# Performance work log

Hardware: AMD Instinct MI355X
Metric: run time of the kernel (lower is better)

The kernel has to match this reference:

```python
"""Hybrid parallel-head-group backbone for a diffusion / flow-matching generator over latent tokens.

Each layer is a single adaLN-modulated mixer sub-layer (Hymba-style parallel head groups):
  pre-RMSNorm -> adaLN shift/scale -> ONE combined input projection whose columns are split into
  [GQA q | k | v | pooling channels | Fourier channels | SiLU gate (full mixing width)] ->
  three token mixers in parallel (A: GQA with per-head q/k RMSNorm and 2-D axial rotary, swept in
  128-query blocks; B: multi-scale centred mean-pooling minus identity; C: 2-D DFT real part) ->
  concat over head groups * SiLU(gate) -> ONE output projection -> adaLN gate -> residual add.
Context tokens are an un-noised prefix run through the same weights, modulated by c_ctx, reading only
context; latent queries attend in one softmax to all latent keys plus all context keys.

Inputs:  x (BATCH, SEQ, D_MODEL), c (BATCH, D_MODEL), ctx (BATCH, CTX_LEN, D_MODEL), c_ctx (D_MODEL,),
         per-layer parameters stacked along a leading DEPTH axis, final_norm_g (D_MODEL,).
Output:  latent stream (BATCH, SEQ, D_MODEL).
"""
import jax, jax.numpy as jnp
from jax import lax

D_MODEL = 2048
BATCH = 8
SEQ = 2048
DEPTH = 2

CTX_LEN = 256
GRID_W = 64
D_MIX = D_MODEL
HEAD_DIM = 128
ATTN_W = D_MIX // 2
N_HEADS = ATTN_W // HEAD_DIM
N_KV_HEADS = 2
GQA_GROUP = N_HEADS // N_KV_HEADS
KV_W = N_KV_HEADS * HEAD_DIM
POOL_W = D_MIX // 4
POOL_WINDOWS = (2, 4, 8, 16)
POOL_GROUPS = len(POOL_WINDOWS)
POOL_GC = POOL_W // POOL_GROUPS
FOURIER_W = D_MIX - ATTN_W - POOL_W
FOURIER_GROUPS = 4
FOURIER_GC = FOURIER_W // FOURIER_GROUPS
OFF_Q = 0
OFF_K = OFF_Q + ATTN_W
OFF_V = OFF_K + KV_W
OFF_POOL = OFF_V + KV_W
OFF_FOURIER = OFF_POOL + POOL_W
OFF_GATE = OFF_FOURIER + FOURIER_W
IN_W = OFF_GATE + D_MIX
Q_BLOCK = 128
ROPE_THETA = 10000.0
AXIS_ROT = HEAD_DIM // 2
EPS = 1e-6


def rmsnorm(x, g):
    xf = x.astype(jnp.float32)
    y = xf * lax.rsqrt(jnp.mean(xf * xf, axis=-1, keepdims=True) + EPS)
    return (y * g.astype(jnp.float32)).astype(x.dtype)


def axial_rope_tables(n):
    """cos/sin of shape (n, 2, AXIS_ROT//2): axis 0 = row angles, axis 1 = column angles."""
    rows_count = n // GRID_W
    row = jnp.broadcast_to(jnp.arange(rows_count, dtype=jnp.float32)[:, None], (rows_count, GRID_W)).reshape(-1)
    col = jnp.broadcast_to(jnp.arange(GRID_W, dtype=jnp.float32)[None, :], (rows_count, GRID_W)).reshape(-1)
    inv = ROPE_THETA ** (-jnp.arange(0, AXIS_ROT, 2, dtype=jnp.float32) / AXIS_ROT)
    ang = jnp.stack([row[:, None] * inv, col[:, None] * inv], axis=1)
    return jnp.cos(ang), jnp.sin(ang)


def apply_axial_rope(x, cos, sin):
    """x (B, N, H, HEAD_DIM); first 64 dims rotate by row, last 64 by column (rotate-half per axis)."""
    B, N, H, _ = x.shape
    xr = x.astype(jnp.float32).reshape(B, N, H, 2, 2, AXIS_ROT // 2)
    x1, x2 = xr[..., 0, :], xr[..., 1, :]
    c = cos[None, :, None]
    s = sin[None, :, None]
    out = jnp.stack([x1 * c - x2 * s, x2 * c + x1 * s], axis=-2)
    return out.reshape(B, N, H, HEAD_DIM).astype(x.dtype)


def attend(qg, keys, vals):
    """qg (B, Q, KV, G, HD); keys/vals (B, S, KV, HD) -> (B, Q, KV, G, HD). Softmax in float32."""
    s = jnp.einsum('bqkgd,bskd->bkgqs', qg, keys, preferred_element_type=jnp.float32) * (HEAD_DIM ** -0.5)
    p = jax.nn.softmax(s, axis=-1).astype(vals.dtype)
    return jnp.einsum('bkgqs,bskd->bqkgd', p, vals)


def latent_attention(q, k, v, kc, vc):
    """Latent queries attend to [context keys ; latent keys] in one softmax, in 128-query blocks."""
    B, N = q.shape[:2]
    keys = jnp.concatenate([kc, k], axis=1)
    vals = jnp.concatenate([vc, v], axis=1)
    nb = N // Q_BLOCK
    qb = q.reshape(B, nb, Q_BLOCK, N_KV_HEADS, GQA_GROUP, HEAD_DIM).transpose(1, 0, 2, 3, 4, 5)
    o = lax.map(lambda qi: attend(qi, keys, vals), qb)
    return o.transpose(1, 0, 2, 3, 4, 5).reshape(B, N, ATTN_W)


def context_attention(qc, kc, vc):
    """Context queries attend to context keys only (no positions)."""
    B, C = qc.shape[:2]
    qg = qc.reshape(B, C, N_KV_HEADS, GQA_GROUP, HEAD_DIM)
    return attend(qg, kc, vc).reshape(B, C, ATTN_W)


def multiscale_pool(u, pool_w, pool_scale):
    """u (B, N, POOL_W): 4 channel groups, centred mean over windows 2/4/8/16 (cumulative-sum form,
    padding excluded from the count) minus the token, per-group linear map, per-channel scale."""
    B, N, _ = u.shape
    uf = u.astype(jnp.float32).reshape(B, N, POOL_GROUPS, POOL_GC)
    cs = jnp.concatenate([jnp.zeros((B, 1, POOL_GROUPS, POOL_GC), jnp.float32), jnp.cumsum(uf, axis=1)], axis=1)
    t = jnp.arange(N, dtype=jnp.int32)
    outs = []
    for gi, win in enumerate(POOL_WINDOWS):
        lo = jnp.clip(t - win // 2, 0, N - 1)
        hi = jnp.clip(t + (win - win // 2) - 1, 0, N - 1)
        cnt = (hi - lo + 1).astype(jnp.float32)
        csg = cs[:, :, gi]
        win_sum = jnp.take(csg, hi + 1, axis=1) - jnp.take(csg, lo, axis=1)
        outs.append(win_sum / cnt[None, :, None] - uf[:, :, gi])
    pooled = jnp.stack(outs, axis=2).astype(u.dtype)
    y = jnp.einsum('bngc,gcd->bngd', pooled, pool_w).reshape(B, N, POOL_W)
    return y * pool_scale


def fourier_mix(u, fourier_w):
    """u (B, N, FOURIER_W): per channel group, real part of the orthonormal 2-D DFT over
    (positions, group channels), then a per-group linear map."""
    B, N, _ = u.shape
    uf = u.astype(jnp.float32).reshape(B, N, FOURIER_GROUPS, FOURIER_GC)
    f = jnp.fft.fft2(uf, axes=(1, 3), norm='ortho').real.astype(u.dtype)
    return jnp.einsum('bngc,gcd->bngd', f, fourier_w).reshape(B, N, FOURIER_W)


def split_proj(p):
    return (p[..., OFF_Q:OFF_K], p[..., OFF_K:OFF_V], p[..., OFF_V:OFF_POOL],
            p[..., OFF_POOL:OFF_FOURIER], p[..., OFF_FOURIER:OFF_GATE], p[..., OFF_GATE:])


def merge_branches(att, u_pool, u_four, g, pool_w, pool_scale, fourier_w, w_out):
    mixed = jnp.concatenate([att, multiscale_pool(u_pool, pool_w, pool_scale), fourier_mix(u_four, fourier_w)], axis=-1)
    return (mixed * jax.nn.silu(g)) @ w_out


def setup_inputs(seed: int = 0) -> dict:
    key = jax.random.key(seed)
    ks = jax.random.split(key, 20)
    f32 = jnp.float32
    nrm = lambda k, shape: jax.random.normal(k, shape, f32)
    return {
        "x": nrm(ks[0], (BATCH, SEQ, D_MODEL)),
        "c": nrm(ks[1], (BATCH, D_MODEL)),
        "ctx": nrm(ks[2], (BATCH, CTX_LEN, D_MODEL)),
        "c_ctx": nrm(ks[3], (D_MODEL,)),
        "ada_w": nrm(ks[4], (DEPTH, D_MODEL, 3 * D_MODEL)) * (0.5 * D_MODEL ** -0.5),
        "ada_b": nrm(ks[5], (DEPTH, 3 * D_MODEL)) * 0.01,
        "norm_g": 1.0 + 0.02 * nrm(ks[6], (DEPTH, D_MODEL)),
        "w_in": nrm(ks[7], (DEPTH, D_MODEL, IN_W)) * (D_MODEL ** -0.5),
        "q_norm_g": 1.0 + 0.02 * nrm(ks[8], (DEPTH, HEAD_DIM)),
        "k_norm_g": 1.0 + 0.02 * nrm(ks[9], (DEPTH, HEAD_DIM)),
        "pool_w": nrm(ks[10], (DEPTH, POOL_GROUPS, POOL_GC, POOL_GC)) * (POOL_GC ** -0.5),
        "pool_scale": 1.0 + 0.02 * nrm(ks[11], (DEPTH, POOL_W)),
        "fourier_w": nrm(ks[12], (DEPTH, FOURIER_GROUPS, FOURIER_GC, FOURIER_GC)) * (FOURIER_GC ** -0.5),
        "w_out": nrm(ks[13], (DEPTH, D_MIX, D_MODEL)) * (D_MIX ** -0.5),
        "final_norm_g": 1.0 + 0.02 * nrm(ks[14], (D_MODEL,)),
    }


def reference(x, c, ctx, c_ctx, ada_w, ada_b, norm_g, w_in, q_norm_g, k_norm_g,
              pool_w, pool_scale, fourier_w, w_out, final_norm_g):
    B, N, _ = x.shape
    C = ctx.shape[1]
    cos, sin = axial_rope_tables(N)
    xc = ctx
    for l in range(DEPTH):
        last = l == DEPTH - 1
        shift, scale, gate = jnp.split(jax.nn.silu(c) @ ada_w[l] + ada_b[l], 3, axis=-1)
        shift_c, scale_c, gate_c = jnp.split(jax.nn.silu(c_ctx) @ ada_w[l] + ada_b[l], 3, axis=-1)
        h = rmsnorm(x, norm_g[l]) * (1.0 + scale[:, None]) + shift[:, None]
        hc = rmsnorm(xc, norm_g[l]) * (1.0 + scale_c) + shift_c

        if last:
            pkv = hc @ w_in[l][:, OFF_K:OFF_POOL]
            kc, vc = pkv[..., :KV_W], pkv[..., KV_W:]
        else:
            qc, kc, vc, upc, ufc, gc = split_proj(hc @ w_in[l])
        kc = rmsnorm(kc.reshape(B, C, N_KV_HEADS, HEAD_DIM), k_norm_g[l])
        vc = vc.reshape(B, C, N_KV_HEADS, HEAD_DIM)

        q, k, v, up, uf, g = split_proj(h @ w_in[l])
        q = apply_axial_rope(rmsnorm(q.reshape(B, N, N_HEADS, HEAD_DIM), q_norm_g[l]), cos, sin)
        k = apply_axial_rope(rmsnorm(k.reshape(B, N, N_KV_HEADS, HEAD_DIM), k_norm_g[l]), cos, sin)
        v = v.reshape(B, N, N_KV_HEADS, HEAD_DIM)
        att = latent_attention(q, k, v, kc, vc)
        out = merge_branches(att, up, uf, g, pool_w[l], pool_scale[l], fourier_w[l], w_out[l])
        x_new = x + gate[:, None] * out

        if not last:
            qc = rmsnorm(qc.reshape(B, C, N_HEADS, HEAD_DIM), q_norm_g[l])
            attc = context_attention(qc, kc, vc)
            outc = merge_branches(attc, upc, ufc, gc, pool_w[l], pool_scale[l], fourier_w[l], w_out[l])
            xc = xc + gate_c * outc
        x = x_new
    return rmsnorm(x, final_norm_g)
```

## Files before the change

### kernel.hip

```cpp
#include <hip/hip_runtime.h>
#include <hip/hip_cooperative_groups.h>
#include <hip/hip_bf16.h>
#include <cstdio>
#include <cstdint>
namespace cg = cooperative_groups;

#ifndef MK_MULTI
#define MK_MULTI 0
#endif

constexpr int DM = 2048, NB = 8, SEQ = 2048, CTXL = 256, DEPTH = 2;
constexpr int ML = NB * SEQ, MC = NB * CTXL, MT = ML + MC, SKV = SEQ + CTXL;
constexpr int INW = 4608, OFFP = 1536, OFFF = 2048, OFFG = 2560;
constexpr float EPS = 1e-6f;
constexpr int NWAVES = 8, NTHR = 512;

constexpr size_t MiB = 1u << 20;
constexpr size_t WS_CTL = 0;
constexpr size_t WS_MODP = 1 * MiB;
constexpr size_t WS_MOD = 16 * MiB;
constexpr size_t WS_ROPE = 16 * MiB + 512 * 1024;
constexpr size_t WS_MFOLD = 17 * MiB;
constexpr size_t WS_WINT = 18 * MiB;
constexpr size_t WS_WFT = 50 * MiB;
constexpr size_t WS_WOUTT = 58 * MiB;
constexpr size_t WS_DFTL = 74 * MiB;
constexpr size_t WS_DFTC = 90 * MiB;
constexpr size_t WS_H = 91 * MiB;
constexpr size_t WS_QB = 163 * MiB;
constexpr size_t WS_KRAW = 199 * MiB;
constexpr size_t WS_KB = 208 * MiB;
constexpr size_t WS_VB = 217 * MiB;
constexpr size_t WS_UPW = 226 * MiB;
constexpr size_t WS_SG = 244 * MiB;
constexpr size_t WS_ABT = 316 * MiB;
constexpr size_t WS_ABTC = 348 * MiB;
constexpr size_t WS_XC1 = 352 * MiB;
constexpr size_t WS_END = 368 * MiB;

constexpr int RING_BYTES = 131072;
constexpr int OST_OFF = 66 * 1024;
constexpr int LDS_BYTES = 136 * 1024;

#define LAS __attribute__((address_space(3)))
typedef unsigned short bf16_t;
typedef short bf16x8 __attribute__((ext_vector_type(8)));
typedef float f32x4 __attribute__((ext_vector_type(4)));
typedef float f32x16 __attribute__((ext_vector_type(16)));
typedef short s16x4 __attribute__((ext_vector_type(4)));
typedef unsigned u32x4 __attribute__((ext_vector_type(4)));
typedef unsigned u32x2 __attribute__((ext_vector_type(2)));

__device__ __forceinline__ int opaque_tid() { int t = threadIdx.x; asm volatile("" : "+v"(t)); return t; }
template <class T> __device__ __forceinline__ T* opaque_ptr(T* p) { int z = 0; asm volatile("" : "+s"(z)); return p + z; }
__device__ __forceinline__ unsigned f2bf(float f) { unsigned u = __builtin_bit_cast(unsigned, f); return (u + 0x7fffu + ((u >> 16) & 1u)) >> 16; }
typedef float f32x2_t __attribute__((ext_vector_type(2))); typedef __bf16 bf16x2_t __attribute__((ext_vector_type(2)));
// ... 8 lines not shown
    for (int o = 1; o < 64; o <<= 1) v += __shfl_xor(v, o);
    return v;
}
__device__ __forceinline__ int kvrow(int grow) {
    if (grow < ML) return (grow >> 11) * SKV + CTXL + (grow & 2047);
    const int rc = grow - ML; return (rc >> 8) * SKV + (rc & 255);
}

namespace pg8 {
constexpr int BM = 256, BK = 64, HALF = 128, HTB = HALF * BK * 2, NXCD = 8, WGM = 8;
__host__ __device__ __forceinline__ int lds_byte(int r, int c) { const int st = (r >> 4) * 2 + (c >> 5), rr = r & 15, cc = c & 31, ob = rr * 64 + cc * 2; return st * 1024 + (ob ^ (((ob >> 9) & 1) << 5)); }
__host__ __device__ __forceinline__ void stage_rc(int b, int& R, int& C) { const int st = b / 1024, sb = b % 1024, swz = sb ^ (((sb >> 9) & 1) << 5); R = (st >> 1) * 16 + swz / 64; C = (st & 1) * 32 + (swz % 64) / 2; }
__host__ __device__ __forceinline__ int perm32(int rho) { const int n = rho >> 4, i = rho & 15; return 8 * (i >> 2) + 4 * n + (i & 3); }

struct Unit { int pm, pn, z; };
struct Gemm { const bf16_t* A; const bf16_t* Bt; int lda, ldb, K; long zA, zB; };

struct StaticOrder {
    int nM, nN, nMN, nwg, G, c;
    __device__ void init(int nM_, int nN_, int nZ_, int G_, int c_) { nM = nM_; nN = nN_; nMN = nM_ * nN_; nwg = nMN * nZ_; G = G_; c = c_; }
    __device__ bool next(int i, Unit& u) const {
        const long L = (long)i * G + c; if (L >= nwg) return false;
        int wgid = (int)L; { const int q = nwg / NXCD, r = nwg % NXCD, xcd = wgid % NXCD, off = wgid / NXCD; wgid = (xcd < r ? xcd * (q + 1) : r * (q + 1) + (xcd - r) * q) + off; }
        u.z = wgid / nMN; wgid -= u.z * nMN;
        const int nig = WGM * nN, gid = wgid / nig, fm = gid * WGM, gsz = (nM - fm) < WGM ? (nM - fm) : WGM;
        u.pm = fm + ((wgid % nig) % gsz); u.pn = (wgid % nig) / gsz; return true;
    }
};

template <class Epi>
__device__ __forceinline__ void gemm_phase(LAS unsigned char* lds, const Gemm g, const StaticOrder& S, const Epi& E) {
    const int tid = opaque_tid(), wid = __builtin_amdgcn_readfirstlane(tid >> 6), lane = tid & 63, wr = wid >> 2, wc = wid & 3, fr = lane & 15, fq = lane >> 4;
    const int K = g.K, nt = K / BK;
    unsigned voffA[2], voffB[2];
#pragma unroll
    for (int i = 0; i < 2; ++i) { int R, C; stage_rc(tid * 16 + i * 8192, R, C); const int Rb = Epi::PERM ? ((R & ~31) + perm32(R & 31)) : R;
        voffA[i] = (unsigned)(R * g.lda + C) * 2u; voffB[i] = (unsigned)(Rb * g.ldb + C) * 2u; }
    const size_t kstep = (size_t)(BK * 2);
    const size_t hstepA = (size_t)HALF * g.lda * 2, hstepB = (size_t)HALF * g.ldb * 2;
    const unsigned ldsw = (unsigned)wid * 1024u;
    const int aoff = lds_byte(wr * 64 + fr, fq * 8), boff = lds_byte(wc * 32 + fr, fq * 8);
#define PG8_SA(b, h) (((b) * 2 + (h)) * HTB)
#define PG8_SB(b, h) ((4 + (b) * 2 + (h)) * HTB)
#define PG8_STAGE(bufoff, gbase, voff) do { _Pragma("unroll") for (int _i = 0; _i < 2; ++_i) \
        __builtin_amdgcn_global_load_lds((const unsigned*)((const char*)(gbase) + (voff)[_i]), (LAS unsigned*)(lds + (bufoff) + ldsw + _i * 8192), 16, 0, 0); } while (0)
#define PG8_LDA(dst, b, h) do { _Pragma("unroll") for (int m = 0; m < 4; ++m) _Pragma("unroll") for (int k = 0; k < 2; ++k) dst[m][k] = *(const LAS bf16x8*)(lds + PG8_SA(b, h) + aoff + m * 2048 + k * 1024); } while (0)
#define PG8_LDB(dst, b, h) do { _Pragma("unroll") for (int n = 0; n < 2; ++n) _Pragma("unroll") for (int k = 0; k < 2; ++k) dst[n][k] = *(const LAS bf16x8*)(lds + PG8_SB(b, h) + boff + n * 2048 + k * 1024); } while (0)
#define PG8_MMA(ai, bj, At, Bt) do { __builtin_amdgcn_s_setprio(1); _Pragma("unroll") for (int m = 0; m < 4; ++m) _Pragma("unroll") for (int n = 0; n < 2; ++n) _Pragma("unroll") for (int k = 0; k < 2; ++k) \
        acc[ai][bj][m][n] = __builtin_amdgcn_mfma_f32_16x16x32_bf16(Bt[n][k], At[m][k], acc[ai][bj][m][n], 0, 0, 0); __builtin_amdgcn_s_setprio(0); } while (0)
#define PG8_WAIT_V(n) asm volatile("s_waitcnt vmcnt(" #n ")" ::: "memory")
#define PG8_WAIT_L(n) asm volatile("s_waitcnt lgkmcnt(" #n ")" ::: "memory")
#define PG8_BAR __builtin_amdgcn_s_barrier()
#define PG8_SCHED __builtin_amdgcn_sched_barrier(0)
    Unit cur, nxt; int ui = 0;
    if (!S.next(0, cur)) return;
    f32x4 acc[2][2][4][2];
#pragma unroll
    for (int a = 0; a < 2; ++a)
#pragma unroll
        for (int b = 0; b < 2; ++b)
#pragma unroll
            for (int m = 0; m < 4; ++m)
#pragma unroll
                for (int n = 0; n < 2; ++n) acc[a][b][m][n] = (f32x4){0.f, 0.f, 0.f, 0.f};
    bf16x8 At[4][2], B0[2][2], B1[2][2];
    const char* cA = (const char*)g.A + ((size_t)cur.z * g.zA + (size_t)cur.pm * BM * g.lda) * 2;
    const char* cB = (const char*)g.Bt + ((size_t)cur.z * g.zB + (size_t)cur.pn * BM * g.ldb) * 2;
    PG8_STAGE(PG8_SB(0, 0), cB, voffB); PG8_STAGE(PG8_SB(0, 1), cB + hstepB, voffB); PG8_STAGE(PG8_SA(0, 0), cA, voffA); PG8_STAGE(PG8_SA(0, 1), cA + hstepA, voffA);
    if (wr == 1) PG8_BAR;
    PG8_WAIT_V(2); PG8_BAR;
    PG8_STAGE(PG8_SB(1, 0), cB + kstep, voffB); PG8_STAGE(PG8_SA(1, 0), cA + kstep, voffA); PG8_STAGE(PG8_SB(1, 1), cB + hstepB + kstep, voffB);
    PG8_WAIT_V(6); PG8_BAR;
    for (;;) {
        const bool has_next = S.next(ui + 1, nxt);
        const char* nA = has_next ? (const char*)g.A + ((size_t)nxt.z * g.zA + (size_t)nxt.pm * BM * g.lda) * 2 : cA;
        const char* nB = has_next ? (const char*)g.Bt + ((size_t)nxt.z * g.zB + (size_t)nxt.pn * BM * g.ldb) * 2 : cB;
        for (int t = 0; t < nt; t += 2) {
            const bool last = (t == nt - 2);
            const char* a1 = cA + (size_t)(t + 1) * kstep;
            const char* a2 = last ? nA : cA + (size_t)(t + 2) * kstep; const char* b2 = last ? nB : cB + (size_t)(t + 2) * kstep;
            const char* a3 = a2 + kstep; const char* b3 = b2 + kstep;
            PG8_LDB(B0, 0, 0); PG8_LDB(B1, 0, 1); PG8_SCHED; PG8_LDA(At, 0, 0); PG8_STAGE(PG8_SA(1, 1), a1 + hstepA, voffA);
            PG8_WAIT_V(8); PG8_WAIT_L(0); PG8_BAR; PG8_MMA(0, 0, At, B0); PG8_MMA(0, 1, At, B1); PG8_BAR; PG8_SCHED;
            PG8_LDA(At, 0, 1); PG8_STAGE(PG8_SB(0, 0), b2, voffB); PG8_STAGE(PG8_SB(0, 1), b2 + hstepB, voffB); PG8_STAGE(PG8_SA(0, 0), a2, voffA);
            PG8_WAIT_V(8); PG8_WAIT_L(0); PG8_BAR; PG8_MMA(1, 0, At, B0); PG8_MMA(1, 1, At, B1); PG8_BAR; PG8_SCHED;
            PG8_LDB(B0, 1, 0); PG8_LDB(B1, 1, 1); PG8_SCHED; PG8_LDA(At, 1, 0); PG8_STAGE(PG8_SA(0, 1), a2 + hstepA, voffA);
            PG8_WAIT_V(8); PG8_WAIT_L(0); PG8_BAR; PG8_MMA(0, 0, At, B0); PG8_MMA(0, 1, At, B1); PG8_BAR; PG8_SCHED;
            PG8_LDA(At, 1, 1); PG8_STAGE(PG8_SB(1, 0), b3, voffB); PG8_STAGE(PG8_SB(1, 1), b3 + hstepB, voffB); PG8_STAGE(PG8_SA(1, 0), a3, voffA);
            PG8_WAIT_V(8); PG8_WAIT_L(0); PG8_BAR; PG8_MMA(1, 0, At, B0); PG8_MMA(1, 1, At, B1); PG8_BAR; PG8_SCHED;
        }
        if (wr == 0) PG8_BAR;
// ... 84 lines not shown
            u32x4 sg[4][2];
#pragma unroll
            for (int m = 0; m < 4; ++m)
#pragma unroll
                for (int bj = 0; bj < 2; ++bj) sg[m][bj] = *(const u32x4*)(SG + (size_t)(row0 + ai * 128 + m * 16) * 2048 + col0 + bj * 128);
#pragma unroll
            for (int m = 0; m < 4; ++m) {
                const size_t off = (size_t)(row0 + ai * 128 + m * 16) * 2048 + col0;
#pragma unroll
                for (int bj = 0; bj < 2; ++bj) { const f32x4 v0 = acc[ai][bj][m][0] * norm, v1 = acc[ai][bj][m][1] * norm;
                    const u32x4 s = sg[m][bj];
                    u32x4 w; w.x = cvt_pk_bf16(v0[0] * bf_lo(s.x), v0[1] * bf_hi(s.x)); w.y = cvt_pk_bf16(v0[2] * bf_lo(s.y), v0[3] * bf_hi(s.y));
                    w.z = cvt_pk_bf16(v1[0] * bf_lo(s.z), v1[1] * bf_hi(s.z)); w.w = cvt_pk_bf16(v1[2] * bf_lo(s.w), v1[3] * bf_hi(s.w));
                    *(u32x4*)(MIX + off + bj * 128) = w; } }
            asm volatile("" ::: "memory");
        }
    }
};
struct EpiOut {
    static constexpr bool PERM = false;
    const float* xsrc; const float* csrc; float* xdst; float* cdst; const float* mod;
    __device__ __forceinline__ void operator()(AccRef acc, const pg8::Unit& u, int wr, int wc, int fr, int fq) const {
        const int rowt = u.pm * 256; const bool lat = rowt < ML;
        const int modrow = lat ? (rowt >> 11) : 8;
        const float* src = lat ? xsrc + (size_t)rowt * 2048 : csrc + (size_t)(rowt - ML) * 2048;
        float* dst = lat ? xdst + (size_t)rowt * 2048 : cdst + (size_t)(rowt - ML) * 2048;
        const int col0 = u.pn * 256 + wc * 32 + 4 * fq;
        f32x4 gv[2][2];
#pragma unroll
        for (int bj = 0; bj < 2; ++bj)
// ... 136 lines not shown
    const u32x4 s = *(const u32x4*)(Gb + off);
    u32x4 w; w.x = pk2(bf_lo(v.x) * bf_lo(s.x), bf_hi(v.x) * bf_hi(s.x)); w.y = pk2(bf_lo(v.y) * bf_lo(s.y), bf_hi(v.y) * bf_hi(s.y));
    w.z = pk2(bf_lo(v.z) * bf_lo(s.z), bf_hi(v.z) * bf_hi(s.z)); w.w = pk2(bf_lo(v.w) * bf_lo(s.w), bf_hi(v.w) * bf_hi(s.w));
    *(u32x4*)(Mb + off) = w; }
  asm volatile("s_waitcnt lgkmcnt(0)" ::: "memory");
  __syncthreads();
#undef SLOAD
#undef SWRITE
#undef SWAIT
#undef RESC
}
#undef KSWZ
#undef SBAR
}

struct Args {
    const float *x, *c, *ctx, *c_ctx, *ada_w, *ada_b, *norm_g, *w_in, *q_norm_g, *k_norm_g, *pool_w, *pool_scale, *fourier_w, *w_out, *final_norm_g;
    float* out; unsigned char* ws; int ph_lo, ph_hi;
};

__device__ __forceinline__ void transpose_item(const float* W, int ldw, int col0, int ncols, bf16_t* WT, int dst_row0, LAS float* scr, int item, int lane) {
    const int nblk = ncols / 32, kb = item / nblk, nb = item % nblk, k0 = 64 * kb, n0 = 32 * nb;
#pragma unroll 8
    for (int i = 0; i < 32; ++i) { const int kk = 2 * i + (lane >> 5); scr[kk * 33 + (lane & 31)] = W[(size_t)(k0 + kk) * ldw + col0 + n0 + (lane & 31)]; }
    asm volatile("s_waitcnt lgkmcnt(0)" ::: "memory");
    const int cidx = lane & 7;
#pragma unroll
    for (int j = 0; j < 4; ++j) { const int n = (lane >> 3) + 8 * j; const LAS float* s = scr + (8 * cidx) * 33 + n;
        u32x4 o; o.x = pk2(s[0 * 33], s[1 * 33]); o.y = pk2(s[2 * 33], s[3 * 33]); o.z = pk2(s[4 * 33], s[5 * 33]); o.w = pk2(s[6 * 33], s[7 * 33]);
        *(u32x4*)(WT + (size_t)(dst_row0 + n0 + n) * 2048 + k0 + 8 * cidx) = o; }
// ... 30 lines not shown
    }
    {
        LAS float* scr = (LAS float*)(lds + wave * 16384);
        constexpr int I_QKV = 32 * 48, I_G = 32 * 64, I_O = 32 * 64, I_L = I_QKV + I_G + I_O;
        for (int it = gw; it < 2 * I_L; it += NGW) {
            const int l = it / I_L; int r = it % I_L;
            const float* win = a.w_in + (size_t)l * 2048 * INW;
            bf16_t* wint = (bf16_t*)(ws + WS_WINT) + (size_t)l * 4096 * 2048;
            if (r < I_QKV) { transpose_item(win, INW, 0, 1536, wint, 0, scr, r, lane); continue; } r -= I_QKV;
            if (r < I_G) { transpose_item(win, INW, OFFG, 2048, wint, 2048, scr, r, lane); continue; } r -= I_G;
            transpose_item(a.w_out + (size_t)l * 2048 * 2048, 2048, 0, 2048, (bf16_t*)(ws + WS_WOUTT) + (size_t)l * 2048 * 2048, 0, scr, r, lane);
        }
    }
    {
        bf16_t* dl = (bf16_t*)(ws + WS_DFTL);
        for (int ch = gt; ch < 2048 * 512; ch += NGT) {
            const int k = ch >> 9, j0 = (ch & 511) * 8, part = j0 >> 11, n0 = j0 & 2047;
            float v[8];
#pragma unroll
            for (int e = 0; e < 8; ++e) { const int idx = (k * (n0 + e)) & 2047; const float t = (float)idx * (1.0f / 1024.0f); v[e] = part ? -sinpif(t) : cospif(t); }
            u32x4 o; o.x = pk2(v[0], v[1]); o.y = pk2(v[2], v[3]); o.z = pk2(v[4], v[5]); o.w = pk2(v[6], v[7]);
            *(u32x4*)(dl + (size_t)k * 4096 + j0) = o;
        }
        bf16_t* dc = (bf16_t*)(ws + WS_DFTC);
        for (int ch = gt; ch < 256 * 64; ch += NGT) {
            const int k = ch >> 6, j0 = (ch & 63) * 8, part = j0 >> 8, n0 = j0 & 255;
            float v[8];
#pragma unroll
            for (int e = 0; e < 8; ++e) { const int idx = (k * (n0 + e)) & 255; const float t = (float)idx * (1.0f / 128.0f); v[e] = part ? -sinpif(t) : cospif(t); }
            u32x4 o; o.x = pk2(v[0], v[1]); o.y = pk2(v[2], v[3]); o.z = pk2(v[4], v[5]); o.w = pk2(v[6], v[7]);
            *(u32x4*)(dc + (size_t)k * 512 + j0) = o;
        }
    }
    {
        float* rc = (float*)(ws + WS_ROPE); float* rs = rc + 2048;
        for (int e = gt; e < 2048; e += NGT) { const int p = e >> 5, i = e & 31;
            const float inv = powf(10000.0f, -(float)(2 * i) / 64.0f); const float ang = (float)p * inv;
// ... 90 lines not shown
        float cs = 1.f, sn = 0.f;
        if (lat) { const int n = row & 2047, p = axis ? (n & 63) : (n >> 6); cs = rc[p * 32 + i]; sn = rs[p * 32 + i]; }
        const int h0 = (!lat && l == DEPTH - 1) ? 8 : 0;
        const int krow = kvrow(row);
        for (int h = h0; h < 10; ++h) {
            const bool isq = h < 8;
            const bf16_t* src = isq ? QB + (size_t)row * 1024 + h * 128 : KRAW + (size_t)row * 256 + (h - 8) * 128;
            bf16_t* dst = isq ? QB + (size_t)row * 1024 + h * 128 : KB + (size_t)krow * 256 + (h - 8) * 128;
            const float x1 = bf2f(src[d1]), x2 = bf2f(src[d2]);
            const float ss = wave_sum(x1 * x1 + x2 * x2);
            const float rstd = 1.0f / sqrtf(ss * (1.0f / 128.0f) + EPS);
            const float y1 = x1 * rstd * (isq ? qg1 : kg1), y2 = x2 * rstd * (isq ? qg2 : kg2);
            dst[d1] = (bf16_t)f2bf(y1 * cs - y2 * sn); dst[d2] = (bf16_t)f2bf(y2 * cs + y1 * sn);
        }
    }
}

__device__ __forceinline__ void phase_pool(const Args& a, int l, int vcu, int G) {
    const int tid = opaque_tid(); const int gt = vcu * NTHR + tid, NGT = G * NTHR;
    unsigned char* ws = opaque_ptr(a.ws);
    const bf16_t* UPW = (const bf16_t*)(ws + WS_UPW); const bf16_t* SG = (const bf16_t*)(ws + WS_SG); bf16_t* MIX = (bf16_t*)(ws + WS_H);
    const int nrows = (l == 0) ? MT : ML;
    for (int it = gt; it < nrows * 64; it += NGT) {
        const int row = it >> 6, chunk = it & 63, gi = chunk >> 4, hw = 1 << gi;
        int t, nseq, seq0;
        if (row < ML) { t = row & 2047; nseq = SEQ; seq0 = row - t; } else { const int rc = row - ML; t = rc & 255; nseq = CTXL; seq0 = row - t; }
        const int lo = max(t - hw, 0), hi = min(t + hw - 1, nseq - 1);
        float s[8];
#pragma unroll
        for (int e = 0; e < 8; ++e) s[e] = 0.f;
// ... 23 lines not shown
        for (int j = 0; j < 8; ++j) { v[j] = xr[64 * j]; s += (v[j].x * v[j].x + v[j].y * v[j].y) + (v[j].z * v[j].z + v[j].w * v[j].w); }
        const float rstd = 1.0f / sqrtf(wave_sum(s) * (1.0f / 2048.0f) + EPS);
        const f32x4* gp = (const f32x4*)a.final_norm_g + lane;
#pragma unroll
        for (int j = 0; j < 8; ++j) xr[64 * j] = (v[j] * rstd) * gp[64 * j];
    }
}

constexpr int N_PHASES = 13;
__global__ void __launch_bounds__(NTHR, 2) mega_fwd(Args a) {
    extern __shared__ __attribute__((aligned(16))) unsigned char lds_raw[];
    LAS unsigned char* lds = (LAS unsigned char*)lds_raw;
    const int G = gridDim.x, bx = blockIdx.x;
    const int vcu = (G % 8 == 0) ? (bx % 8) * (G / 8) + bx / 8 : bx;
    unsigned char* ws = opaque_ptr(a.ws);
    bf16_t* H = (bf16_t*)(ws + WS_H); bf16_t* QB = (bf16_t*)(ws + WS_QB); bf16_t* KRAW = (bf16_t*)(ws + WS_KRAW);
    bf16_t* KB = (bf16_t*)(ws + WS_KB); bf16_t* VB = (bf16_t*)(ws + WS_VB); bf16_t* UPW = (bf16_t*)(ws + WS_UPW); bf16_t* SG = (bf16_t*)(ws + WS_SG);
    bf16_t* ABT = (bf16_t*)(ws + WS_ABT); bf16_t* ABTC = (bf16_t*)(ws + WS_ABTC);

    for (int ph = a.ph_lo; ph < a.ph_hi; ++ph) {
        if (ph == 0) phase_p0a(a, lds, vcu, G);
        else if (ph == 1) phase_p0b(a, vcu, G);
        else if (ph == N_PHASES - 1) phase_final(a, vcu, G);
        else {
            const int l = (ph - 2) / 5, s = (ph - 2) % 5;
            const bf16_t* WINT = (const bf16_t*)(ws + WS_WINT) + (size_t)l * 4096 * 2048;
            const bf16_t* WFT = (const bf16_t*)(ws + WS_WFT) + (size_t)l * 1024 * 2048;
            const bf16_t* WOUTT = (const bf16_t*)(ws + WS_WOUTT) + (size_t)l * 2048 * 2048;
            if (s == 0) phase_p1(a, l, vcu, G);
            else if (s == 1) {
                { pg8::Gemm g{H, WINT, 2048, 2048, 2048, 0, 0}; pg8::StaticOrder S; S.init((l == 0 ? MT : ML) / 256, 16, 1, G, bx);
                  EpiInProj E{QB, KRAW, VB, UPW, SG, 0, 0}; pg8::gemm_phase<EpiInProj>(lds, g, S, E); }
                if (l != 0) { pg8::Gemm g{H + (size_t)ML * 2048, WINT + (size_t)1024 * 2048, 2048, 2048, 2048, 0, 0}; pg8::StaticOrder S; S.init(MC / 256, 2, 1, G, (bx + 64) % G);
                  EpiInProj E{QB, KRAW, VB, UPW, SG, ML, 4}; pg8::gemm_phase<EpiInProj>(lds, g, S, E); }
                { pg8::Gemm g{WFT, H, 2048, 2048, 2048, 0, 0}; pg8::StaticOrder S; S.init(4, (l == 0 ? MT : ML) / 256, 1, G, (bx + 128) % G);
                  EpiFourT E{ABT, ABTC}; pg8::gemm_phase<EpiFourT>(lds, g, S, E); }
            }
            else if (s == 2) phase_p2b(a, l, vcu, G);
            else if (s == 3) {
                const int nU = 512 + (l == 0 ? 64 : 0);
                for (int i = vcu; i < nU; i += G) {
                    int b, h, kvh, seq; size_t qrow0;
                    if (i < 512) { const int pair = i >> 5, w = i & 31; b = pair >> 1; kvh = pair & 1; h = kvh * 4 + (w >> 3); qrow0 = (size_t)b * SEQ + (w & 7) * 256; seq = SKV; }
                    else { const int j = i - 512; b = j >> 3; h = j & 7; kvh = h >> 2; qrow0 = (size_t)ML + b * CTXL; seq = CTXL; }
                    att::attn_dense_body(QB + qrow0 * 1024 + h * 128, KB + (size_t)b * SKV * 256 + kvh * 128, VB + (size_t)b * SKV * 256 + kvh * 128,
                                         SG + qrow0 * 2048 + h * 128, H + qrow0 * 2048 + h * 128, seq, (char*)lds_raw);
                }
                { pg8::Gemm g{(const bf16_t*)(ws + WS_DFTL), ABT, 4096, 4096, 4096, 0, (long)512 * 4096}; pg8::StaticOrder S; S.init(8, 2, 8, G, (bx + 128) % G);
                  EpiDft E{H, SG, 0, SEQ, 1.0f / 512.0f}; pg8::gemm_phase<EpiDft>(lds, g, S, E); }
                if (l == 0) { pg8::Gemm g{(const bf16_t*)(ws + WS_DFTC), ABTC, 512, 512, 512, 0, (long)512 * 512}; pg8::StaticOrder S; S.init(1, 2, 8, G, (bx + 64) % G);
                  EpiDft E{H, SG, ML, CTXL, 0.005524271728019903f}; pg8::gemm_phase<EpiDft>(lds, g, S, E); }
                phase_pool(a, l, vcu, G);
            }
            else {
                pg8::Gemm g{H, WOUTT, 2048, 2048, 2048, 0, 0}; pg8::StaticOrder S; S.init((l == 0 ? MT : ML) / 256, 8, 1, G, bx);
                EpiOut E{l == 0 ? a.x : a.out, a.ctx, a.out, (float*)(ws + WS_XC1), (const float*)(ws + WS_MOD) + (size_t)l * 9 * 6144};
                pg8::gemm_phase<EpiOut>(lds, g, S, E);
            }
        }
        if (ph + 1 < a.ph_hi) cg::this_grid().sync();
    }
}

extern "C" void kernel_launch(void* const* d_in, const int* in_sizes, int n_in, void* d_out, int out_size, void* d_ws, size_t ws_size, hipStream_t stream) {
    static int grid = 0;
    if (grid == 0) {
        if (n_in != 15 || out_size != ML * DM || ws_size < WS_END) { fprintf(stderr, "kernel_launch: unexpected shapes (n_in %d out %d ws %zu)\n", n_in, out_size, ws_size); grid = -1; return; }
        int dev = 0, cus = 0, per_cu = 0;
        hipGetDevice(&dev); hipDeviceGetAttribute(&cus, hipDeviceAttributeMultiprocessorCount, dev);
        if (hipFuncSetAttribute((const void*)mega_fwd, hipFuncAttributeMaxDynamicSharedMemorySize, LDS_BYTES) != hipSuccess) { fprintf(stderr, "kernel_launch: hipFuncSetAttribute failed\n"); grid = -1; return; }
        if (hipOccupancyMaxActiveBlocksPerMultiprocessor(&per_cu, (const void*)mega_fwd, NTHR, LDS_BYTES) != hipSuccess || per_cu < 1) { fprintf(stderr, "kernel_launch: occupancy query failed (%d)\n", per_cu); per_cu = 1; }
        (void)hipGetLastError();
        grid = cus * (per_cu > 1 ? 1 : per_cu);
        fprintf(stderr, "kernel_launch: grid %d (cus %d, per_cu %d)\n", grid, cus, per_cu);
    }
    if (grid < 0) return;
    Args a{};
    a.x = (const float*)d_in[0]; a.c = (const float*)d_in[1]; a.ctx = (const float*)d_in[2]; a.c_ctx = (const float*)d_in[3];
    a.ada_w = (const float*)d_in[4]; a.ada_b = (const float*)d_in[5]; a.norm_g = (const float*)d_in[6]; a.w_in = (const float*)d_in[7];
    a.q_norm_g = (const float*)d_in[8]; a.k_norm_g = (const float*)d_in[9]; a.pool_w = (const float*)d_in[10]; a.pool_scale = (const float*)d_in[11];
    a.fourier_w = (const float*)d_in[12]; a.w_out = (const float*)d_in[13]; a.final_norm_g = (const float*)d_in[14];
    a.out = (float*)d_out; a.ws = (unsigned char*)d_ws;
#if MK_MULTI
    for (int ph = 0; ph < N_PHASES; ++ph) { a.ph_lo = ph; a.ph_hi = ph + 1; hipLaunchKernelGGL(mega_fwd, dim3(grid), dim3(NTHR), LDS_BYTES, stream, a); }
#else
    a.ph_lo = 0; a.ph_hi = N_PHASES;
    void* args[] = {&a};
    hipError_t e = hipLaunchCooperativeKernel((const void*)mega_fwd, dim3(grid), dim3(NTHR), args, LDS_BYTES, stream);
    if (e != hipSuccess) fprintf(stderr, "kernel_launch: cooperative launch failed: %s (grid %d)\n", hipGetErrorString(e), grid);
#endif
}
```

Baseline: 2.497 ms.

## Fold DFT by real-input symmetry and replace grid sync with hierarchical XCD barrier

The latent 2-D DFT GEMM is halved by exploiting even/odd symmetry of real inputs. A pre-pass builds folded even/odd operands plus a Nyquist term, and a new epilogue writes both rows k and SEQ-k from a single accumulator tile. Separately, the cooperative-groups grid sync is replaced by a custom two-level per-XCD atomic barrier with a timeout, which needs a workspace memset on every launch. The changes cut DFT FLOPs and barrier latency at the cost of an extra folding pass and a more fragile hand-written barrier.

```diff
diff --git a/kernel.hip b/kernel.hip
--- a/kernel.hip
+++ b/kernel.hip
@@ -36,10 +36,13 @@
 constexpr size_t WS_ABT = 316 * MiB;
 constexpr size_t WS_ABTC = 348 * MiB;
 constexpr size_t WS_XC1 = 352 * MiB;
-constexpr size_t WS_END = 368 * MiB;
+constexpr size_t WS_AEBO = 368 * MiB;
+constexpr size_t WS_NYQ = 384 * MiB;
+constexpr size_t WS_END = 385 * MiB;
 
 constexpr int RING_BYTES = 131072;
 constexpr int OST_OFF = 66 * 1024;
+constexpr int MISC_OFF = 132 * 1024;
 constexpr int LDS_BYTES = 136 * 1024;
 
 #define LAS __attribute__((address_space(3)))
@@ -78,7 +81,8 @@
 __host__ __device__ __forceinline__ int perm32(int rho) { const int n = rho >> 4, i = rho & 15; return 8 * (i >> 2) + 4 * n + (i & 3); }
 
 struct Unit { int pm, pn, z; };
-struct Gemm { const bf16_t* A; const bf16_t* Bt; int lda, ldb, K; long zA, zB; };
+struct Gemm { const bf16_t* A; const bf16_t* Bt; int lda, ldb, K; long tA, hA, tB, hB, zA, zB; };
+__device__ __forceinline__ Gemm make_gemm(const bf16_t* A, const bf16_t* Bt, int lda, int ldb, int K, long zA = 0, long zB = 0) { return Gemm{A, Bt, lda, ldb, K, 256L * lda, 128L * lda, 256L * ldb, 128L * ldb, zA, zB}; }
 
 struct StaticOrder {
     int nM, nN, nMN, nwg, G, c;
@@ -101,7 +105,7 @@
     for (int i = 0; i < 2; ++i) { int R, C; stage_rc(tid * 16 + i * 8192, R, C); const int Rb = Epi::PERM ? ((R & ~31) + perm32(R & 31)) : R;
         voffA[i] = (unsigned)(R * g.lda + C) * 2u; voffB[i] = (unsigned)(Rb * g.ldb + C) * 2u; }
     const size_t kstep = (size_t)(BK * 2);
-    const size_t hstepA = (size_t)HALF * g.lda * 2, hstepB = (size_t)HALF * g.ldb * 2;
+    const size_t hstepA = (size_t)g.hA * 2, hstepB = (size_t)g.hB * 2;
     const unsigned ldsw = (unsigned)wid * 1024u;
     const int aoff = lds_byte(wr * 64 + fr, fq * 8), boff = lds_byte(wc * 32 + fr, fq * 8);
 #define PG8_SA(b, h) (((b) * 2 + (h)) * HTB)
@@ -128,8 +132,8 @@
 #pragma unroll
                 for (int n = 0; n < 2; ++n) acc[a][b][m][n] = (f32x4){0.f, 0.f, 0.f, 0.f};
     bf16x8 At[4][2], B0[2][2], B1[2][2];
-    const char* cA = (const char*)g.A + ((size_t)cur.z * g.zA + (size_t)cur.pm * BM * g.lda) * 2;
-    const char* cB = (const char*)g.Bt + ((size_t)cur.z * g.zB + (size_t)cur.pn * BM * g.ldb) * 2;
+    const char* cA = (const char*)g.A + ((size_t)cur.z * g.zA + (size_t)cur.pm * g.tA) * 2;
+    const char* cB = (const char*)g.Bt + ((size_t)cur.z * g.zB + (size_t)cur.pn * g.tB) * 2;
     PG8_STAGE(PG8_SB(0, 0), cB, voffB); PG8_STAGE(PG8_SB(0, 1), cB + hstepB, voffB); PG8_STAGE(PG8_SA(0, 0), cA, voffA); PG8_STAGE(PG8_SA(0, 1), cA + hstepA, voffA);
     if (wr == 1) PG8_BAR;
     PG8_WAIT_V(2); PG8_BAR;
@@ -137,8 +141,8 @@
     PG8_WAIT_V(6); PG8_BAR;
     for (;;) {
         const bool has_next = S.next(ui + 1, nxt);
-        const char* nA = has_next ? (const char*)g.A + ((size_t)nxt.z * g.zA + (size_t)nxt.pm * BM * g.lda) * 2 : cA;
-        const char* nB = has_next ? (const char*)g.Bt + ((size_t)nxt.z * g.zB + (size_t)nxt.pn * BM * g.ldb) * 2 : cB;
+        const char* nA = has_next ? (const char*)g.A + ((size_t)nxt.z * g.zA + (size_t)nxt.pm * g.tA) * 2 : cA;
+        const char* nB = has_next ? (const char*)g.Bt + ((size_t)nxt.z * g.zB + (size_t)nxt.pn * g.tB) * 2 : cB;
         for (int t = 0; t < nt; t += 2) {
             const bool last = (t == nt - 2);
             const char* a1 = cA + (size_t)(t + 1) * kstep;
@@ -253,6 +257,27 @@
                     w.z = cvt_pk_bf16(v1[0] * bf_lo(s.z), v1[1] * bf_hi(s.z)); w.w = cvt_pk_bf16(v1[2] * bf_lo(s.w), v1[3] * bf_hi(s.w));
                     *(u32x4*)(MIX + off + bj * 128) = w; } }
             asm volatile("" ::: "memory");
+        }
+    }
+};
+struct EpiDftF {
+    static constexpr bool PERM = true;
+    bf16_t* MIX; const bf16_t* SG; const float* NYQ; float norm;
+    __device__ __forceinline__ void gate_store(size_t off, f32x4 v0, f32x4 v1) const {
+        const u32x4 s = *(const u32x4*)(SG + off);
+        u32x4 w; w.x = cvt_pk_bf16(v0[0] * bf_lo(s.x), v0[1] * bf_hi(s.x)); w.y = cvt_pk_bf16(v0[2] * bf_lo(s.y), v0[3] * bf_hi(s.y));
+        w.z = cvt_pk_bf16(v1[0] * bf_lo(s.z), v1[1] * bf_hi(s.z)); w.w = cvt_pk_bf16(v1[2] * bf_lo(s.w), v1[3] * bf_hi(s.w));
+        *(u32x4*)(MIX + off) = w;
+    }
+    __device__ __forceinline__ void operator()(AccRef acc, const pg8::Unit& u, int wr, int wc, int fr, int fq) const {
+        const int b = u.z, ch0 = u.pn * 128 + wc * 32 + 8 * fq, kb = u.pm * 128 + wr * 64 + fr;
+        const f32x4 t0 = *(const f32x4*)(NYQ + b * 512 + ch0), t1 = *(const f32x4*)(NYQ + b * 512 + ch0 + 4);
+#pragma unroll
+        for (int m = 0; m < 4; ++m) {
+            const int k = kb + m * 16; const float sgn = (k & 1) ? -1.0f : 1.0f;
+            const f32x4 P0 = acc[0][0][m][0] + t0 * sgn, P1 = acc[0][0][m][1] + t1 * sgn, Q0 = acc[1][1][m][0], Q1 = acc[1][1][m][1];
+            gate_store((size_t)(b * SEQ + k) * 2048 + 1536 + ch0, (P0 - Q0) * norm, (P1 - Q1) * norm);
+            if (k > 0) gate_store((size_t)(b * SEQ + SEQ - k) * 2048 + 1536 + ch0, (P0 + Q0) * norm, (P1 + Q1) * norm);
         }
     }
 };
@@ -419,6 +444,67 @@
 #undef SBAR
 }
 
+#define XB_TMO      128
+#define XB_XCNT(j)  (256  + 64 * (j))
+#define XB_XSUB(j)  (1280 + 64 * (j))
+#define XB_XGEN(j)  (2304 + 64 * (j))
+#define XB_TOP      3328
+#define XB_TOPGEN   3392
+#define XCD_BAR_WORDS 3456
+#define XB_SPIN_CAP (1u << 18)
+__device__ __forceinline__ unsigned xb_ld(unsigned* p)              { return __hip_atomic_load(p, __ATOMIC_RELAXED, __HIP_MEMORY_SCOPE_AGENT); }
+__device__ __forceinline__ unsigned xb_add(unsigned* p, unsigned v) { return __hip_atomic_fetch_add(p, v, __ATOMIC_RELAXED, __HIP_MEMORY_SCOPE_AGENT); }
+__device__ __forceinline__ unsigned xb_xcc_id() { return (unsigned)__builtin_amdgcn_s_getreg((3 << 11) | 20) & 0xFu; }
+#define XB_SPIN(cond, bar) do { unsigned _sp = 0; while (cond) { __builtin_amdgcn_s_sleep(1); \
+    if ((++_sp & 255u) == 0u) { if (xb_ld(&(bar)[XB_TMO])) break; if (_sp > XB_SPIN_CAP) { atomicAdd(&(bar)[XB_TMO], 1u); break; } } } } while (0)
+struct XcdBarrier { unsigned* bar; unsigned x; volatile LAS unsigned* st; };
+__device__ __forceinline__ XcdBarrier xcd_barrier_post(unsigned* bar, volatile LAS unsigned* st) {
+    XcdBarrier b; b.bar = bar; b.x = xb_xcc_id(); b.st = st;
+    if (threadIdx.x == 0) (void)xb_add(&bar[XB_XCNT(b.x)], 1u);
+    return b;
+}
+__device__ __forceinline__ void xcd_barrier_complete(unsigned* bar, unsigned x, unsigned& nloc, unsigned& nx) {
+    const unsigned G = gridDim.x * gridDim.y * gridDim.z;
+    unsigned sum, cnt, mine, sp = 0u;
+    for (;;) {
+        sum = 0u; cnt = 0u; mine = 0u;
+#pragma unroll
+        for (unsigned j = 0; j < 16; ++j) { const unsigned c = xb_ld(&bar[XB_XCNT(j)]); sum += c; cnt += (c > 0u) ? 1u : 0u; mine = (j == x) ? c : mine; }
+        if (sum == G) break;
+        __builtin_amdgcn_s_sleep(1);
+        if ((++sp & 255u) == 0u) { if (xb_ld(&bar[XB_TMO])) break; if (sp > XB_SPIN_CAP) { atomicAdd(&bar[XB_TMO], 1u); break; } }
+    }
+    nloc = mine > 0u ? mine : 1u; nx = cnt > 0u ? cnt : 1u;
+}
+__device__ __forceinline__ void xcd_barrier(const XcdBarrier& b) {
+    asm volatile("s_waitcnt vmcnt(0)" ::: "memory");
+    __syncthreads();
+    if (threadIdx.x == 0) {
+        unsigned* bar = b.bar;
+        __builtin_amdgcn_s_waitcnt(0);
+        unsigned nloc = b.st[0], nx = b.st[1];
+        if (nloc == 0u) { xcd_barrier_complete(bar, b.x, nloc, nx); b.st[0] = nloc; b.st[1] = nx; }
+        const unsigned old = xb_add(&bar[XB_XSUB(b.x)], 1u);
+        const unsigned gen = old / nloc;
+        if (old + 1u == (gen + 1u) * nloc) {
+            __builtin_amdgcn_fence(__ATOMIC_RELEASE, "agent");
+            asm volatile("s_waitcnt vmcnt(0)" ::: "memory");
+            const unsigned og = xb_add(&bar[XB_TOP], 1u);
+            const unsigned tg = og / nx;
+            if (og + 1u == (tg + 1u) * nx) xb_add(&bar[XB_TOPGEN], 1u);
+            else XB_SPIN(xb_ld(&bar[XB_TOPGEN]) == tg, bar);
+            __builtin_amdgcn_fence(__ATOMIC_ACQUIRE, "agent");
+            xb_add(&bar[XB_XGEN(b.x)], 1u);
+            asm volatile("s_waitcnt vmcnt(0)" ::: "memory");
+        } else {
+            XB_SPIN(xb_ld(&bar[XB_XGEN(b.x)]) == gen, bar);
+            __builtin_amdgcn_fence(__ATOMIC_ACQUIRE, "agent");
+            asm volatile("s_waitcnt vmcnt(0)" ::: "memory");
+        }
+    }
+    __syncthreads();
+}
+
 struct Args {
     const float *x, *c, *ctx, *c_ctx, *ada_w, *ada_b, *norm_g, *w_in, *q_norm_g, *k_norm_g, *pool_w, *pool_scale, *fourier_w, *w_out, *final_norm_g;
     float* out; unsigned char* ws; int ph_lo, ph_hi;
@@ -479,13 +565,13 @@
     }
     {
         bf16_t* dl = (bf16_t*)(ws + WS_DFTL);
-        for (int ch = gt; ch < 2048 * 512; ch += NGT) {
-            const int k = ch >> 9, j0 = (ch & 511) * 8, part = j0 >> 11, n0 = j0 & 2047;
+        for (int ch = gt; ch < 2048 * 128; ch += NGT) {
+            const int r = ch >> 7, n0 = (ch & 127) * 8, part = r >> 10, k = r & 1023;
             float v[8];
 #pragma unroll
-            for (int e = 0; e < 8; ++e) { const int idx = (k * (n0 + e)) & 2047; const float t = (float)idx * (1.0f / 1024.0f); v[e] = part ? -sinpif(t) : cospif(t); }
+            for (int e = 0; e < 8; ++e) { const int idx = (k * (n0 + e)) & 2047; const float t = (float)idx * (1.0f / 1024.0f); v[e] = part ? sinpif(t) : cospif(t); }
             u32x4 o; o.x = pk2(v[0], v[1]); o.y = pk2(v[2], v[3]); o.z = pk2(v[4], v[5]); o.w = pk2(v[6], v[7]);
-            *(u32x4*)(dl + (size_t)k * 4096 + j0) = o;
+            *(u32x4*)(dl + (size_t)r * 1024 + n0) = o;
         }
         bf16_t* dc = (bf16_t*)(ws + WS_DFTC);
         for (int ch = gt; ch < 256 * 64; ch += NGT) {
@@ -606,6 +692,40 @@
             dst[d1] = (bf16_t)f2bf(y1 * cs - y2 * sn); dst[d2] = (bf16_t)f2bf(y2 * cs + y1 * sn);
         }
     }
+    {
+        const bf16_t* ABT = (const bf16_t*)(ws + WS_ABT); bf16_t* AEBO = (bf16_t*)(ws + WS_AEBO); float* NYQ = (float*)(ws + WS_NYQ);
+        const bf16_t* SG = (const bf16_t*)(ws + WS_SG); bf16_t* MIX = (bf16_t*)(ws + WS_H);
+        for (int it = gw; it < NB * 512; it += NGW) {
+            const int b = it >> 9, ch = it & 511;
+            const bf16_t* Ap = ABT + (size_t)it * 4096; const bf16_t* Bp = Ap + 2048;
+            float alt = 0.f;
+#pragma unroll
+            for (int h = 0; h < 2; ++h) {
+                const int n0 = (h * 64 + lane) * 8;
+                const u32x4 av = *(const u32x4*)(Ap + n0), am = *(const u32x4*)(Ap + 2040 - n0), bv = *(const u32x4*)(Bp + n0), bm = *(const u32x4*)(Bp + 2040 - n0);
+                const float a0m = n0 ? bf2f(Ap[2048 - n0]) : 0.f, b0m = n0 ? bf2f(Bp[2048 - n0]) : 0.f;
+                float a[8] = {bf_lo(av.x), bf_hi(av.x), bf_lo(av.y), bf_hi(av.y), bf_lo(av.z), bf_hi(av.z), bf_lo(av.w), bf_hi(av.w)};
+                float bb[8] = {bf_lo(bv.x), bf_hi(bv.x), bf_lo(bv.y), bf_hi(bv.y), bf_lo(bv.z), bf_hi(bv.z), bf_lo(bv.w), bf_hi(bv.w)};
+                float ar[8] = {a0m, bf_hi(am.w), bf_lo(am.w), bf_hi(am.z), bf_lo(am.z), bf_hi(am.y), bf_lo(am.y), bf_hi(am.x)};
+                float br[8] = {b0m, bf_hi(bm.w), bf_lo(bm.w), bf_hi(bm.z), bf_lo(bm.z), bf_hi(bm.y), bf_lo(bm.y), bf_hi(bm.x)};
+#pragma unroll
+                for (int e = 0; e < 8; ++e) { const float sg_ = (e & 1) ? -1.f : 1.f; alt += sg_ * (a[e] + ar[e]); }
+                float ae[8], bo[8];
+#pragma unroll
+                for (int e = 0; e < 8; ++e) { ae[e] = a[e] + ar[e]; bo[e] = bb[e] - br[e]; }
+                if (n0 == 0) bo[0] = 0.f;
+                u32x4 o; o.x = pk2(ae[0], ae[1]); o.y = pk2(ae[2], ae[3]); o.z = pk2(ae[4], ae[5]); o.w = pk2(ae[6], ae[7]);
+                *(u32x4*)(AEBO + ((size_t)(b * 2 + 0) * 512 + ch) * 1024 + n0) = o;
+                u32x4 p; p.x = pk2(bo[0], bo[1]); p.y = pk2(bo[2], bo[3]); p.z = pk2(bo[4], bo[5]); p.w = pk2(bo[6], bo[7]);
+                *(u32x4*)(AEBO + ((size_t)(b * 2 + 1) * 512 + ch) * 1024 + n0) = p;
+            }
+            const float a1024 = bf2f(Ap[1024]);
+            const float tot = wave_sum(alt) + a1024;
+            if (lane == 0) { NYQ[it] = a1024;
+                const size_t off = (size_t)(b * SEQ + 1024) * 2048 + 1536 + ch;
+                MIX[off] = (bf16_t)f2bf(tot * (1.0f / 512.0f) * bf2f(SG[off])); }
+        }
+    }
 }
 
 __device__ __forceinline__ void phase_pool(const Args& a, int l, int vcu, int G) {
@@ -659,6 +779,10 @@
     const int G = gridDim.x, bx = blockIdx.x;
     const int vcu = (G % 8 == 0) ? (bx % 8) * (G / 8) + bx / 8 : bx;
     unsigned char* ws = opaque_ptr(a.ws);
+    volatile LAS unsigned* misc = (volatile LAS unsigned*)(lds + MISC_OFF);
+    if (threadIdx.x < 2) misc[threadIdx.x] = 0u;
+    __syncthreads();
+    XcdBarrier bar = xcd_barrier_post((unsigned*)(a.ws + WS_CTL), misc);
     bf16_t* H = (bf16_t*)(ws + WS_H); bf16_t* QB = (bf16_t*)(ws + WS_QB); bf16_t* KRAW = (bf16_t*)(ws + WS_KRAW);
     bf16_t* KB = (bf16_t*)(ws + WS_KB); bf16_t* VB = (bf16_t*)(ws + WS_VB); bf16_t* UPW = (bf16_t*)(ws + WS_UPW); bf16_t* SG = (bf16_t*)(ws + WS_SG);
     bf16_t* ABT = (bf16_t*)(ws + WS_ABT); bf16_t* ABTC = (bf16_t*)(ws + WS_ABTC);
@@ -674,11 +798,11 @@
             const bf16_t* WOUTT = (const bf16_t*)(ws + WS_WOUTT) + (size_t)l * 2048 * 2048;
             if (s == 0) phase_p1(a, l, vcu, G);
             else if (s == 1) {
-                { pg8::Gemm g{H, WINT, 2048, 2048, 2048, 0, 0}; pg8::StaticOrder S; S.init((l == 0 ? MT : ML) / 256, 16, 1, G, bx);
+                { pg8::Gemm g = pg8::make_gemm(H, WINT, 2048, 2048, 2048); pg8::StaticOrder S; S.init((l == 0 ? MT : ML) / 256, 16, 1, G, bx);
                   EpiInProj E{QB, KRAW, VB, UPW, SG, 0, 0}; pg8::gemm_phase<EpiInProj>(lds, g, S, E); }
-                if (l != 0) { pg8::Gemm g{H + (size_t)ML * 2048, WINT + (size_t)1024 * 2048, 2048, 2048, 2048, 0, 0}; pg8::StaticOrder S; S.init(MC / 256, 2, 1, G, (bx + 64) % G);
+                if (l != 0) { pg8::Gemm g = pg8::make_gemm(H + (size_t)ML * 2048, WINT + (size_t)1024 * 2048, 2048, 2048, 2048); pg8::StaticOrder S; S.init(MC / 256, 2, 1, G, (bx + 64) % G);
                   EpiInProj E{QB, KRAW, VB, UPW, SG, ML, 4}; pg8::gemm_phase<EpiInProj>(lds, g, S, E); }
-                { pg8::Gemm g{WFT, H, 2048, 2048, 2048, 0, 0}; pg8::StaticOrder S; S.init(4, (l == 0 ? MT : ML) / 256, 1, G, (bx + 128) % G);
+                { pg8::Gemm g = pg8::make_gemm(WFT, H, 2048, 2048, 2048); pg8::StaticOrder S; S.init(4, (l == 0 ? MT : ML) / 256, 1, G, (bx + 128) % G);
                   EpiFourT E{ABT, ABTC}; pg8::gemm_phase<EpiFourT>(lds, g, S, E); }
             }
             else if (s == 2) phase_p2b(a, l, vcu, G);
@@ -691,19 +815,20 @@
                     att::attn_dense_body(QB + qrow0 * 1024 + h * 128, KB + (size_t)b * SKV * 256 + kvh * 128, VB + (size_t)b * SKV * 256 + kvh * 128,
                                          SG + qrow0 * 2048 + h * 128, H + qrow0 * 2048 + h * 128, seq, (char*)lds_raw);
                 }
-                { pg8::Gemm g{(const bf16_t*)(ws + WS_DFTL), ABT, 4096, 4096, 4096, 0, (long)512 * 4096}; pg8::StaticOrder S; S.init(8, 2, 8, G, (bx + 128) % G);
-                  EpiDft E{H, SG, 0, SEQ, 1.0f / 512.0f}; pg8::gemm_phase<EpiDft>(lds, g, S, E); }
-                if (l == 0) { pg8::Gemm g{(const bf16_t*)(ws + WS_DFTC), ABTC, 512, 512, 512, 0, (long)512 * 512}; pg8::StaticOrder S; S.init(1, 2, 8, G, (bx + 64) % G);
+                { pg8::Gemm g{(const bf16_t*)(ws + WS_DFTL), (const bf16_t*)(ws + WS_AEBO), 1024, 1024, 1024, 128L * 1024, 1024L * 1024, 128L * 1024, 512L * 1024, 0, 2L * 512 * 1024};
+                  pg8::StaticOrder S; S.init(8, 4, 8, G, bx);
+                  EpiDftF E{H, SG, (const float*)(ws + WS_NYQ), 1.0f / 512.0f}; pg8::gemm_phase<EpiDftF>(lds, g, S, E); }
+                if (l == 0) { pg8::Gemm g = pg8::make_gemm((const bf16_t*)(ws + WS_DFTC), ABTC, 512, 512, 512, 0, (long)512 * 512); pg8::StaticOrder S; S.init(1, 2, 8, G, (bx + 64) % G);
                   EpiDft E{H, SG, ML, CTXL, 0.005524271728019903f}; pg8::gemm_phase<EpiDft>(lds, g, S, E); }
                 phase_pool(a, l, vcu, G);
             }
             else {
-                pg8::Gemm g{H, WOUTT, 2048, 2048, 2048, 0, 0}; pg8::StaticOrder S; S.init((l == 0 ? MT : ML) / 256, 8, 1, G, bx);
+                pg8::Gemm g = pg8::make_gemm(H, WOUTT, 2048, 2048, 2048); pg8::StaticOrder S; S.init((l == 0 ? MT : ML) / 256, 8, 1, G, bx);
                 EpiOut E{l == 0 ? a.x : a.out, a.ctx, a.out, (float*)(ws + WS_XC1), (const float*)(ws + WS_MOD) + (size_t)l * 9 * 6144};
                 pg8::gemm_phase<EpiOut>(lds, g, S, E);
             }
         }
-        if (ph + 1 < a.ph_hi) cg::this_grid().sync();
+        if (ph + 1 < a.ph_hi) xcd_barrier(bar);
     }
 }
 
@@ -726,6 +851,7 @@
     a.q_norm_g = (const float*)d_in[8]; a.k_norm_g = (const float*)d_in[9]; a.pool_w = (const float*)d_in[10]; a.pool_scale = (const float*)d_in[11];
     a.fourier_w = (const float*)d_in[12]; a.w_out = (const float*)d_in[13]; a.final_norm_g = (const float*)d_in[14];
     a.out = (float*)d_out; a.ws = (unsigned char*)d_ws;
+    if (hipMemsetAsync((char*)d_ws + WS_CTL, 0, 16384, stream) != hipSuccess) { fprintf(stderr, "kernel_launch: memset failed\n"); return; }
 #if MK_MULTI
     for (int ph = 0; ph < N_PHASES; ++ph) { a.ph_lo = ph; a.ph_hi = ph + 1; hipLaunchKernelGGL(mega_fwd, dim3(grid), dim3(NTHR), LDS_BYTES, stream, a); }
 #else
```

After: 2.162 ms. -13.4%, faster.
